# Optimization experiments

Hardware: AMD Instinct MI355X
Metric: run time of the kernel (lower is better)

Reference implementation:

```python
"""Hybrid decoder layer with parallel head groups (Hymba-style integration).

One pre-RMSNorm feeds ONE combined input projection whose columns are split
between two head groups:
  * group A: multi-head latent attention (DeepSeek-V3 style): low-rank query
    latent, low-rank compressed KV latent, decoupled shared rotary key.
  * group B: differential attention (Diff-Transformer style): two softmax maps
    per head, their lambda-weighted difference weights the values, followed by
    per-head RMSNorm scaled by (1 - lambda_init).
Both groups use per-head QK RMS normalisation and causal masking. Head outputs
of both groups are concatenated and sent through ONE output projection, then a
dense SwiGLU FFN sub-layer follows (pre-RMSNorm, residual).

Input : x (BATCH, SEQ, D_MODEL) float32
Output: (BATCH, SEQ, D_MODEL) float32
"""
import math
import jax, jax.numpy as jnp
from jax import lax
import numpy as np

D_MODEL = 2048
BATCH = 4
SEQ = 2048
DEPTH = 1

MIX_WIDTH = D_MODEL
MLA_V = 128
MLA_HEADS = (MIX_WIDTH // 2) // MLA_V
MLA_NOPE = 128
MLA_ROPE = 64
MLA_QK = MLA_NOPE + MLA_ROPE
Q_LORA = D_MODEL // 4
KV_LORA = D_MODEL // 4
DIFF_V = 128
DIFF_HEADS = (MIX_WIDTH - MLA_HEADS * MLA_V) // DIFF_V
DIFF_QK = 64
DIFF_ROT = DIFF_QK // 4
ROPE_THETA = 500000.0
D_FF = -(-8 * D_MODEL // (3 * 256)) * 256
Q_BLOCK = 128
EPS = 1e-6

IN_SPLITS = (Q_LORA, KV_LORA, MLA_ROPE,
             DIFF_HEADS * 2 * DIFF_QK, DIFF_HEADS * 2 * DIFF_QK, DIFF_HEADS * DIFF_V)
IN_COLS = sum(IN_SPLITS)


def rmsnorm(x, g):
    xf = x.astype(jnp.float32)
    y = xf * lax.rsqrt(jnp.mean(xf * xf, axis=-1, keepdims=True) + EPS)
    return (y * g.astype(jnp.float32)).astype(x.dtype)


def rope(x, pos):
    """Non-interleaved rotary on the whole last dim of x: (B, S, ..., r)."""
    r = x.shape[-1]
    half = r // 2
    freqs = 1.0 / (ROPE_THETA ** (jnp.arange(0, r, 2, dtype=jnp.float32) / r))
    ang = pos.astype(jnp.float32)[:, None] * freqs[None, :]
    extra = x.ndim - 3
    ang = ang.reshape((1, ang.shape[0]) + (1,) * extra + (half,))
    cos, sin = jnp.cos(ang), jnp.sin(ang)
    xf = x.astype(jnp.float32)
    x1, x2 = xf[..., :half], xf[..., half:]
    out = jnp.concatenate([x1 * cos - x2 * sin, x2 * cos + x1 * sin], axis=-1)
    return out.astype(x.dtype)


def causal_mask(i, seq):
    qpos = i * Q_BLOCK + jnp.arange(Q_BLOCK)
    return jnp.arange(seq)[None, :] <= qpos[:, None]


def mla_attend(q, k, v):
    """q, k: (B, H, S, MLA_QK); v: (B, H, S, MLA_V) -> (B, S, H*MLA_V)."""
    B, H, S, D = q.shape
    nb = S // Q_BLOCK
    scale = 1.0 / math.sqrt(D)
    qb = q.reshape(B, H, nb, Q_BLOCK, D).transpose(2, 0, 1, 3, 4)

    def one_block(args):
        qi, i = args
        s = jnp.einsum('bhqd,bhkd->bhqk', qi, k).astype(jnp.float32) * scale
        s = jnp.where(causal_mask(i, S)[None, None], s, -jnp.inf)
        p = jax.nn.softmax(s, axis=-1)
        return jnp.einsum('bhqk,bhkd->bhqd', p.astype(v.dtype), v)

    out = lax.map(one_block, (qb, jnp.arange(nb)))
    return out.transpose(1, 0, 3, 2, 4).reshape(B, S, H, v.shape[-1])


def diff_attend(q, k, v, lam):
    """q, k: (B, H, 2, S, DIFF_QK); v: (B, H, S, DIFF_V); lam scalar -> (B,S,H,DIFF_V)."""
    B, H, _, S, D = q.shape
    nb = S // Q_BLOCK
    scale = 1.0 / math.sqrt(D)
    qb = q.reshape(B, H, 2, nb, Q_BLOCK, D).transpose(3, 0, 1, 2, 4, 5)

    def one_block(args):
        qi, i = args
        s = jnp.einsum('bhcqd,bhckd->bhcqk', qi, k).astype(jnp.float32) * scale
        s = jnp.where(causal_mask(i, S)[None, None, None], s, -jnp.inf)
        p = jax.nn.softmax(s, axis=-1)
        a = p[:, :, 0] - lam * p[:, :, 1]
        return jnp.einsum('bhqk,bhkd->bhqd', a.astype(v.dtype), v)

    out = lax.map(one_block, (qb, jnp.arange(nb)))
    return out.transpose(1, 0, 3, 2, 4).reshape(B, S, H, v.shape[-1])


def setup_inputs(seed: int = 0) -> dict:
    key = jax.random.key(seed)
    ks = jax.random.split(key, 24)
    f = jnp.float32

    def nrm(k, shape, fan_in):
        return jax.random.normal(k, shape, f) * (fan_in ** -0.5)

    def gain(k, n):
        return 1.0 + 0.02 * jax.random.normal(k, (DEPTH, n), f)

    return {
        "x": jax.random.normal(ks[0], (BATCH, SEQ, D_MODEL), f),
        "attn_norm": gain(ks[1], D_MODEL),
        "w_in": nrm(ks[2], (DEPTH, D_MODEL, IN_COLS), D_MODEL),
        "q_latent_norm": gain(ks[3], Q_LORA),
        "w_q_up": nrm(ks[4], (DEPTH, Q_LORA, MLA_HEADS * MLA_QK), Q_LORA),
        "kv_latent_norm": gain(ks[5], KV_LORA),
        "w_kv_up": nrm(ks[6], (DEPTH, KV_LORA, MLA_HEADS * (MLA_NOPE + MLA_V)), KV_LORA),
        "mla_q_norm": gain(ks[7], MLA_QK),
        "mla_k_norm": gain(ks[8], MLA_QK),
        "mla_out_norm": gain(ks[9], MLA_V),
        "diff_q_norm": gain(ks[10], DIFF_QK),
        "diff_k_norm": gain(ks[11], DIFF_QK),
        "lambda_q1": 0.1 * jax.random.normal(ks[12], (DEPTH, DIFF_QK), f),
        "lambda_k1": 0.1 * jax.random.normal(ks[13], (DEPTH, DIFF_QK), f),
        "lambda_q2": 0.1 * jax.random.normal(ks[14], (DEPTH, DIFF_QK), f),
        "lambda_k2": 0.1 * jax.random.normal(ks[15], (DEPTH, DIFF_QK), f),
        "diff_out_norm": gain(ks[16], DIFF_V),
        "w_o": nrm(ks[17], (DEPTH, MIX_WIDTH, D_MODEL), MIX_WIDTH),
        "ffn_norm": gain(ks[18], D_MODEL),
        "w_gate": nrm(ks[19], (DEPTH, D_MODEL, D_FF), D_MODEL),
        "w_up": nrm(ks[20], (DEPTH, D_MODEL, D_FF), D_MODEL),
        "w_down": nrm(ks[21], (DEPTH, D_FF, D_MODEL), D_FF),
    }


def reference(x, attn_norm, w_in, q_latent_norm, w_q_up, kv_latent_norm, w_kv_up,
              mla_q_norm, mla_k_norm, mla_out_norm, diff_q_norm, diff_k_norm,
              lambda_q1, lambda_k1, lambda_q2, lambda_k2, diff_out_norm, w_o,
              ffn_norm, w_gate, w_up, w_down):
    B, S, _ = x.shape
    pos = jnp.arange(S, dtype=jnp.int32)
    offs = list(np.cumsum(IN_SPLITS)[:-1])

    for l in range(DEPTH):
        lambda_init = 0.8 - 0.6 * math.exp(-0.3 * l)

        h = rmsnorm(x, attn_norm[l])
        proj = h @ w_in[l]
        c_q, c_kv, k_pe, dq, dk, dv = jnp.split(proj, offs, axis=-1)

        q = (rmsnorm(c_q, q_latent_norm[l]) @ w_q_up[l]).reshape(B, S, MLA_HEADS, MLA_QK)
        kv = (rmsnorm(c_kv, kv_latent_norm[l]) @ w_kv_up[l]).reshape(
            B, S, MLA_HEADS, MLA_NOPE + MLA_V)
        k_nope, v_mla = kv[..., :MLA_NOPE], kv[..., MLA_NOPE:]
        k_pe = jnp.broadcast_to(k_pe[:, :, None, :], (B, S, MLA_HEADS, MLA_ROPE))
        k = jnp.concatenate([k_nope, k_pe], axis=-1)
        q = rmsnorm(q, mla_q_norm[l])
        k = rmsnorm(k, mla_k_norm[l])
        q = jnp.concatenate([q[..., :MLA_NOPE], rope(q[..., MLA_NOPE:], pos)], axis=-1)
        k = jnp.concatenate([k[..., :MLA_NOPE], rope(k[..., MLA_NOPE:], pos)], axis=-1)
        o_mla = mla_attend(q.transpose(0, 2, 1, 3), k.transpose(0, 2, 1, 3),
                           v_mla.transpose(0, 2, 1, 3))
        o_mla = rmsnorm(o_mla, mla_out_norm[l]).reshape(B, S, MLA_HEADS * MLA_V)

        dq = rmsnorm(dq.reshape(B, S, DIFF_HEADS, 2, DIFF_QK), diff_q_norm[l])
        dk = rmsnorm(dk.reshape(B, S, DIFF_HEADS, 2, DIFF_QK), diff_k_norm[l])
        dq = jnp.concatenate([rope(dq[..., :DIFF_ROT], pos), dq[..., DIFF_ROT:]], axis=-1)
        dk = jnp.concatenate([rope(dk[..., :DIFF_ROT], pos), dk[..., DIFF_ROT:]], axis=-1)
        lam = (jnp.exp(jnp.sum(lambda_q1[l].astype(jnp.float32) * lambda_k1[l].astype(jnp.float32)))
               - jnp.exp(jnp.sum(lambda_q2[l].astype(jnp.float32) * lambda_k2[l].astype(jnp.float32)))
               + lambda_init)
        dv = dv.reshape(B, S, DIFF_HEADS, DIFF_V).transpose(0, 2, 1, 3)
        o_diff = diff_attend(dq.transpose(0, 2, 3, 1, 4), dk.transpose(0, 2, 3, 1, 4), dv, lam)
        o_diff = (rmsnorm(o_diff, diff_out_norm[l]) * (1.0 - lambda_init)).astype(x.dtype)
        o_diff = o_diff.reshape(B, S, DIFF_HEADS * DIFF_V)

        x = x + jnp.concatenate([o_mla, o_diff], axis=-1) @ w_o[l]

        h = rmsnorm(x, ffn_norm[l])
        x = x + (jax.nn.silu(h @ w_gate[l]) * (h @ w_up[l])) @ w_down[l]

    return x
```

## Files before the change

### kernel.hip

```cpp
#include <hip/hip_runtime.h>
#include <hip/hip_cooperative_groups.h>
#include <cstdio>
#include <cstdint>
namespace cg = cooperative_groups;
namespace pg8 {
#define PG8_LAS __attribute__((address_space(3)))
typedef unsigned short bf16_t;
typedef short bf16x8 __attribute__((ext_vector_type(8)));
typedef float f32x4 __attribute__((ext_vector_type(4)));
typedef unsigned u32x4 __attribute__((ext_vector_type(4)));
constexpr int BM = 256, BK = 64, HALF = 128, HTB = HALF * BK * 2  , STAGE_BYTES = 8 * HTB, NXCD = 8, WGM = 8;

__host__ __device__ __forceinline__ int lds_byte(int r, int c) { const int st = (r >> 4) * 2 + (c >> 5), rr = r & 15, cc = c & 31, ob = rr * 64 + cc * 2; return st * 1024 + (ob ^ (((ob >> 9) & 1) << 5)); }
__host__ __device__ __forceinline__ void stage_rc(int b, int& R, int& C) { const int st = b / 1024, sb = b % 1024, swz = sb ^ (((sb >> 9) & 1) << 5); R = (st >> 1) * 16 + swz / 64; C = (st & 1) * 32 + (swz % 64) / 2; }
__host__ __device__ __forceinline__ int perm32(int rho) { const int n = rho >> 4, i = rho & 15; return 8 * (i >> 2) + 4 * n + (i & 3); }

struct Unit { int pm, pn; };
struct Gemm { const bf16_t* A; const bf16_t* Bt; int M, N, K; };

struct StaticOrder {
    int nM, nN, nwg, G, c;
    __host__ __device__ void init(int M, int N, int G_, int c_) { nM = M / BM; nN = N / BM; nwg = nM * nN; G = G_; c = c_; }
    __host__ __device__ bool next(int i, Unit& u) const {
        const long L = (long)i * G + c; if (L >= nwg) return false;
// ... 105 lines not shown
            for (int b = 0; b < 2; ++b)
#pragma unroll
                for (int m = 0; m < 4; ++m)
#pragma unroll
                    for (int n = 0; n < 2; ++n) acc[a][b][m][n] = (f32x4){0.f, 0.f, 0.f, 0.f};
        cur = nxt; cA = nA; cB = nB; ++ui;
        if constexpr (ALIGN_EPI) { if (wr == 1) PG8_BAR; }
    }
    PG8_WAIT_V(0);
    if constexpr (!ALIGN_EPI) { if (wr == 0) PG8_BAR; }
    PG8_BAR;
    if constexpr (Epi::AFTER_DRAIN) { E.fused(acc, cur, wr, wc, fr, fq, lds, wid, lane); S.done(cur); }
#undef PG8_SA
#undef PG8_SB
#undef PG8_STAGE
#undef PG8_LDA
#undef PG8_LDB
#undef PG8_MMA
#undef PG8_WAIT_V
#undef PG8_WAIT_L
#undef PG8_BAR
#undef PG8_SCHED
}
}

#ifndef PROBE_REP
#define PROBE_REP -1
#endif
#ifndef MK_ONE_LAUNCH
#define MK_ONE_LAUNCH 1
#endif

namespace mk {
#define LAS __attribute__((address_space(3)))
typedef unsigned short bf16_t;
typedef short bf16x8 __attribute__((ext_vector_type(8)));
typedef float f32x4 __attribute__((ext_vector_type(4)));
typedef float f32x16 __attribute__((ext_vector_type(16)));
typedef unsigned u32x4 __attribute__((ext_vector_type(4)));
typedef unsigned u32x2 __attribute__((ext_vector_type(2)));
using pg8::Unit;
using pg8::cvt_pk_bf16;

constexpr int NWAVES = 8, NTHR = 512;
constexpr int M = 8192, DM = 2048, SEQ = 2048;
constexpr int NPROJ = 4096, PROJ_LD = 2048, DFF = 5632;
constexpr float EPS = 1e-6f;
constexpr float LOG2E = 1.4426950408889634f;
constexpr float LOG2_THETA = 18.931568569324174f;
constexpr float LAMBDA_INIT = 0.2f;

constexpr size_t MiB = 1u << 20;
constexpr size_t WS_CTL = 0;
constexpr size_t WS_WIN = 1 * MiB, WS_WQ = 18 * MiB, WS_WKV = 20 * MiB, WS_WO = 22 * MiB, WS_WGU = 30 * MiB, WS_WD = 74 * MiB;
constexpr size_t WS_VTM = 1 * MiB;
constexpr size_t WS_VTD = 74 * MiB;
constexpr size_t WS_HB = 96 * MiB, WS_PROJ = 128 * MiB, WS_QLAT = 160 * MiB, WS_KVLAT = 168 * MiB, WS_SSQL = 176 * MiB, WS_KPE = 177 * MiB;
constexpr size_t WS_QF = 178 * MiB, WS_KNOPE = 202 * MiB, WS_QD = 218 * MiB, WS_KD = 234 * MiB;
constexpr size_t WS_QM = 96 * MiB, WS_KM = 120 * MiB, WS_AO = 144 * MiB, WS_X1B = 96 * MiB, WS_SSQ = 128 * MiB, WS_HMID = 130 * MiB;
constexpr size_t WS_END = 256 * MiB;
constexpr int LDS_BYTES = 163840;

__device__ unsigned g_ctl[8192];
struct Params { const float* in[22]; float* out; unsigned char* ws; int ph_lo, ph_hi; };

__device__ __forceinline__ float bf2f(unsigned short b) { return __uint_as_float((unsigned)b << 16); }
__device__ __forceinline__ float bflo(unsigned w) { return __uint_as_float(w << 16); }
__device__ __forceinline__ float bfhi(unsigned w) { return __uint_as_float(w & 0xffff0000u); }
__device__ __forceinline__ float wave_sum(float v) {
#pragma unroll
    for (int o = 1; o < 64; o <<= 1) v += __shfl_xor(v, o);
    return v;
}
__device__ __forceinline__ int perm16(int s) { return (s & 3) | ((s & 4) << 1) | ((s & 8) >> 1); }
__device__ __forceinline__ void sincos_ang(float ang, float& s, float& c) {
    double rev = (double)ang * 0.15915494309189535;
    rev -= __builtin_rint(rev);
    const float fr = (float)rev;
    s = __builtin_amdgcn_sinf(fr); c = __builtin_amdgcn_cosf(fr);
}
__device__ __forceinline__ float rope_freq(int i, int r) { return exp2f(-(float)(2 * i) / (float)r * LOG2_THETA); }

__device__ __forceinline__ u32x4 pack8(const f32x4& a, const f32x4& b) {
    u32x4 w; w.x = cvt_pk_bf16(a[0], a[1]); w.y = cvt_pk_bf16(a[2], a[3]); w.z = cvt_pk_bf16(b[0], b[1]); w.w = cvt_pk_bf16(b[2], b[3]); return w;
}
__device__ __forceinline__ bf16_t f2bf1(float v) { return (bf16_t)(cvt_pk_bf16(v, v) & 0xffffu); }

__device__ __forceinline__ void store_v(bf16_t* v, int bh, int d0, int r, const f32x4& a, const f32x4& b) {
    *(u32x4*)(v + ((size_t)bh * 2048 + (r & 2047)) * 128 + d0) = pack8(a, b);
}

struct EpiProj {
    static constexpr bool PERM = true, AFTER_DRAIN = false;
    bf16_t* qlat; bf16_t* kvlat; float* ssql; bf16_t* proj; bf16_t* vtd;
    __device__ __forceinline__ void operator()(const f32x4 (&acc)[2][2][4][2], const Unit& u, int wr, int wc, int fr, int fq) const {
        const int row0 = u.pm * 256 + wr * 64 + fr;
        if (u.pn < 4) {
            bf16_t* dst = (u.pn < 2) ? qlat : kvlat; const int t2 = u.pn & 1, lat = u.pn >> 1, col0 = t2 * 256 + wc * 32 + 8 * fq;
#pragma unroll
            for (int ai = 0; ai < 2; ++ai)
#pragma unroll
                for (int m = 0; m < 4; ++m) { const int r = row0 + ai * 128 + m * 16; bf16_t* rowp = dst + (size_t)r * 512 + col0; float sq = 0.f;
#pragma unroll
                    for (int bj = 0; bj < 2; ++bj) { const f32x4 v0 = acc[ai][bj][m][0], v1 = acc[ai][bj][m][1]; *(u32x4*)(rowp + bj * 128) = pack8(v0, v1);
                        sq += (v0[0] * v0[0] + v0[1] * v0[1]) + (v0[2] * v0[2] + v0[3] * v0[3]) + (v1[0] * v1[0] + v1[1] * v1[1]) + (v1[2] * v1[2] + v1[3] * v1[3]); }
                    sq += __shfl_xor(sq, 16); sq += __shfl_xor(sq, 32);
                    if (fq == 0) ssql[(size_t)r * 16 + lat * 8 + t2 * 4 + wc] = sq; }
// ... 73 lines not shown
                        u32x2 w; w.x = cvt_pk_bf16(v[0], v[1]); w.y = cvt_pk_bf16(v[2], v[3]); *(u32x2*)(x1b + o2) = w; }
                s += __shfl_xor(s, 16); s += __shfl_xor(s, 32);
                if (fq == 0) ssq[(size_t)r * 32 + u.pn * 4 + wc] = s; }
        }
    }
};
struct EpiGateUp {
    static constexpr bool PERM = true, AFTER_DRAIN = false;
    const float* ssq; bf16_t* hmid;
    __device__ __forceinline__ void operator()(const f32x4 (&acc)[2][2][4][2], const Unit& u, int wr, int wc, int fr, int fq) const {
        const int row0 = u.pm * 256 + wr * 64 + fr, col0 = u.pn * 128 + wc * 32 + 8 * fq;
        f32x4 sv[8][2];
#pragma unroll
        for (int k = 0; k < 8; ++k) { const f32x4* sp = (const f32x4*)(ssq + (size_t)(row0 + (k >> 2) * 128 + (k & 3) * 16) * 32) + 2 * fq; sv[k][0] = sp[0]; sv[k][1] = sp[1]; }
        float r2[8];
#pragma unroll
        for (int k = 0; k < 8; ++k) { float s = ((sv[k][0][0] + sv[k][0][1]) + (sv[k][0][2] + sv[k][0][3])) + ((sv[k][1][0] + sv[k][1][1]) + (sv[k][1][2] + sv[k][1][3]));
            s += __shfl_xor(s, 16); s += __shfl_xor(s, 32); r2[k] = 1.0f / sqrtf(s * (1.0f / DM) + EPS); }
#pragma unroll
        for (int ai = 0; ai < 2; ++ai)
#pragma unroll
            for (int m = 0; m < 4; ++m) { const int r = row0 + ai * 128 + m * 16; const float rr = r2[ai * 4 + m];
                f32x4 hv[2];
#pragma unroll
                for (int n = 0; n < 2; ++n)
#pragma unroll
                    for (int e = 0; e < 4; ++e) { const float g = acc[ai][0][m][n][e] * rr, up = acc[ai][1][m][n][e] * rr;
                        const float sg = g * __builtin_amdgcn_rcpf(1.0f + __builtin_amdgcn_exp2f(-g * LOG2E)); hv[n][e] = sg * up; }
                *(u32x4*)(hmid + (size_t)r * DFF + col0) = pack8(hv[0], hv[1]); }
    }
};
struct EpiDown {
    static constexpr bool PERM = false, AFTER_DRAIN = false;
    const bf16_t* x1b; float* out;
    __device__ __forceinline__ void operator()(const f32x4 (&acc)[2][2][4][2], const Unit& u, int wr, int wc, int fr, int fq) const {
        const int row0 = u.pm * 256 + wr * 64 + fr, col0 = u.pn * 256 + wc * 32 + 4 * fq;
#pragma unroll
        for (int ai = 0; ai < 2; ++ai) {
            u32x2 xv[4][2][2];
#pragma unroll
            for (int m = 0; m < 4; ++m)
#pragma unroll
                for (int bj = 0; bj < 2; ++bj)
#pragma unroll
                    for (int n = 0; n < 2; ++n) xv[m][bj][n] = *(const u32x2*)(x1b + (size_t)(row0 + ai * 128 + m * 16) * DM + col0 + bj * 128 + n * 16);
#pragma unroll
            for (int m = 0; m < 4; ++m)
#pragma unroll
                for (int bj = 0; bj < 2; ++bj)
#pragma unroll
                    for (int n = 0; n < 2; ++n) { const u32x2 w = xv[m][bj][n]; const f32x4 r = {bflo(w.x), bfhi(w.x), bflo(w.y), bfhi(w.y)};
                        *(f32x4*)(out + (size_t)(row0 + ai * 128 + m * 16) * DM + col0 + bj * 128 + n * 16) = r + acc[ai][bj][m][n]; }
        }
    }
};

struct TItem { const float* src; const float* gain; bf16_t* dst; int ldw, K; bool zero; };
__device__ __forceinline__ TItem p0_item(const Params& p, unsigned char* ws, int it) {
    constexpr int I_IN = 32 * 65, I_Q = 8 * 24, I_KV = 8 * 32, I_O = 32 * 32, I_GU = 32 * 176;
    TItem t; t.gain = nullptr; t.zero = false; int r = it;
    if (r < I_IN) { const int kb = r / 65, nb = r % 65; const int nd = nb * 64; const int ns = nd < 1024 ? nd : (nd < 4096 ? nd + 64 : 1024);
        t.src = p.in[2] + (size_t)(kb * 64) * 4160 + ns; t.ldw = 4160; t.dst = (bf16_t*)(ws + WS_WIN) + (size_t)nd * 2048 + kb * 64; t.K = 2048; return t; } r -= I_IN;
    if (r < I_Q) { const int kb = r / 24, nb = r % 24; t.src = p.in[4] + (size_t)(kb * 64) * 1536 + nb * 64; t.ldw = 1536; t.gain = p.in[3] + kb * 64; t.dst = (bf16_t*)(ws + WS_WQ) + (size_t)(nb * 64) * 512 + kb * 64; t.K = 512; return t; } r -= I_Q;
    if (r < I_KV) { const int kb = r / 32, nb = r % 32; t.src = p.in[6] + (size_t)(kb * 64) * 2048 + nb * 64; t.ldw = 2048; t.gain = p.in[5] + kb * 64; t.dst = (bf16_t*)(ws + WS_WKV) + (size_t)(nb * 64) * 512 + kb * 64; t.K = 512; return t; } r -= I_KV;
    if (r < I_O) { const int kb = r / 32, nb = r % 32; t.src = p.in[17] + (size_t)(kb * 64) * 2048 + nb * 64; t.ldw = 2048; t.dst = (bf16_t*)(ws + WS_WO) + (size_t)(nb * 64) * 2048 + kb * 64; t.K = 2048; return t; } r -= I_O;
    if (r < I_GU) { const int kb = r / 176, nb = r % 176; const int nd = nb * 64; const int tt = nd >> 8, bj = (nd >> 7) & 1, j = nd & 127;
        t.src = (bj ? p.in[20] : p.in[19]) + (size_t)(kb * 64) * DFF + tt * 128 + j; t.ldw = DFF; t.gain = p.in[18] + kb * 64;
        t.dst = (bf16_t*)(ws + WS_WGU) + (size_t)nd * 2048 + kb * 64; t.K = 2048; return t; } r -= I_GU;
    { const int kb = r / 32, nb = r % 32; t.src = p.in[21] + (size_t)(kb * 64) * 2048 + nb * 64; t.ldw = 2048; t.dst = (bf16_t*)(ws + WS_WD) + (size_t)(nb * 64) * DFF + kb * 64; t.K = DFF; return t; }
}
constexpr int P0_NITEMS = 32 * 65 + 8 * 24 + 8 * 32 + 32 * 32 + 32 * 176 + 88 * 32, P0_ITEMS_WD = 88 * 32, P0_ITEMS_EARLY = 32 * 65 + 8 * 24 + 8 * 32, P0_ITEMS_MID = 32 * 32 + 32 * 176;
static_assert(P0_ITEMS_MID == 416 * 16 && P0_ITEMS_EARLY + P0_ITEMS_MID + P0_ITEMS_WD == P0_NITEMS, "conversion item split");
__device__ __forceinline__ void p0_convert(const Params& p, LAS unsigned char* lds, int it0, int NITEMS, int gw, int NGW, int wave, int lane) {
    unsigned char* ws = p.ws;
    LAS float* scr = (LAS float*)(lds + wave * 16640);
    const int ksub = lane >> 4, n4 = (lane & 15) * 4;
    f32x4 v[16];
#define P0_LOAD(T) do { const float* sp_ = (T).src + (size_t)ksub * (T).ldw + n4; \
        _Pragma("unroll") for (int i = 0; i < 16; ++i) v[i] = *(const f32x4*)(sp_ + (size_t)(4 * i) * (T).ldw); } while (0)
    int it = it0 + gw; TItem cur;
    if (it < NITEMS) { cur = p0_item(p, ws, it); P0_LOAD(cur); }
    while (it < NITEMS) {
        if (cur.gain) {
#pragma unroll
            for (int i = 0; i < 16; ++i) v[i] = v[i] * cur.gain[4 * i + ksub];
        }
#pragma unroll
        for (int i = 0; i < 16; ++i) { LAS float* d = scr + (4 * i + ksub) * 65 + n4; d[0] = v[i][0]; d[1] = v[i][1]; d[2] = v[i][2]; d[3] = v[i][3]; }
        const int itn = it + NGW; TItem nxt = cur;
        if (itn < NITEMS) { nxt = p0_item(p, ws, itn); P0_LOAD(nxt); }
        asm volatile("s_waitcnt lgkmcnt(0)" ::: "memory");
        const int c = lane & 7;
#pragma unroll
        for (int j = 0; j < 8; ++j) { const int n = (lane >> 3) + 8 * j; const LAS float* s = scr + (8 * c) * 65 + n;
            u32x4 o; o.x = cvt_pk_bf16(s[0 * 65], s[1 * 65]); o.y = cvt_pk_bf16(s[2 * 65], s[3 * 65]); o.z = cvt_pk_bf16(s[4 * 65], s[5 * 65]); o.w = cvt_pk_bf16(s[6 * 65], s[7 * 65]);
            *(u32x4*)(cur.dst + (size_t)n * cur.K + 8 * c) = o; }
        asm volatile("s_waitcnt lgkmcnt(0)" ::: "memory");
        it = itn; cur = nxt;
    }
#undef P0_LOAD
}
__device__ __forceinline__ void phase0(const Params& p, LAS unsigned char* lds, int gw, int NGW, int wave, int lane) {
    unsigned char* ws = p.ws;
    p0_convert(p, lds, 0, P0_ITEMS_EARLY, gw, NGW, wave, lane);
    const float* x = p.in[0]; const float* g = p.in[1]; bf16_t* hb = (bf16_t*)(ws + WS_HB);
    f32x4 v[8], vn[8];
// ... 122 lines not shown
      for (int j = 0; j < 8; ++j) fn[8 + j] = t[j] * rn;
      unpack8(r0, t);
#pragma unroll
      for (int j = 0; j < 8; ++j) fr[j] = t[j] * rr; }
    float ss = 0.f;
#pragma unroll
    for (int j = 0; j < 16; ++j) ss += fn[j] * fn[j];
#pragma unroll
    for (int j = 0; j < 8; ++j) ss += fr[j] * fr[j];
    ss += __shfl_xor(ss, 1); ss += __shfl_xor(ss, 2); ss += __shfl_xor(ss, 4);
    const float rs = 1.0f / sqrtf(ss * (1.0f / 192.0f) + EPS);
#pragma unroll
    for (int j = 0; j < 16; ++j) fn[j] = fn[j] * rs * gn[j];
    float ro[8];
#pragma unroll
    for (int j = 0; j < 8; ++j) { const float v = fr[j] * rs * gr[j]; const float pv = __shfl_xor(v, 4); ro[j] = v * cs[j] + pv * sns[j]; }
    { float t[8];
#pragma unroll
      for (int j = 0; j < 8; ++j) t[j] = fn[j];
      *(u32x4*)(o + sub * 16) = pack8f(t);
#pragma unroll
      for (int j = 0; j < 8; ++j) t[j] = fn[8 + j];
      *(u32x4*)(o + sub * 16 + 8) = pack8f(t); }
    *(u32x4*)(o + 128 + sub * 8) = pack8f(ro);
}
__device__ __forceinline__ void phase4(const Params& p, int gw, int NGW, int lane) {
    unsigned char* ws = p.ws;
    const bf16_t* qf = (const bf16_t*)(ws + WS_QF); const bf16_t* knope = (const bf16_t*)(ws + WS_KNOPE); const bf16_t* kpe = (const bf16_t*)(ws + WS_KPE);
    bf16_t* qm = (bf16_t*)(ws + WS_QM); bf16_t* km = (bf16_t*)(ws + WS_KM);
    const int h = lane >> 3, sub = lane & 7;
    const float qscale = LOG2E / sqrtf(192.0f), sgn = sub < 4 ? -1.0f : 1.0f;
    float gqn[16], gkn[16], gqr[8], gkr[8], frq[8];
#pragma unroll
    for (int j = 0; j < 16; ++j) { gqn[j] = p.in[7][sub * 16 + j] * qscale; gkn[j] = p.in[8][sub * 16 + j]; }
#pragma unroll
    for (int j = 0; j < 8; ++j) { gqr[j] = p.in[7][128 + sub * 8 + j] * qscale; gkr[j] = p.in[8][128 + sub * 8 + j]; frq[j] = rope_freq((sub * 8 + j) & 31, 64); }
    for (int m = gw; m < M; m += NGW) {
        const int b = m >> 11, sp = m & 2047;
        const bf16_t* q0 = qf + (size_t)m * 1536 + h * 192; const bf16_t* k0 = knope + (size_t)m * 1024 + h * 128 + sub * 16;
        const u32x4 qa = *(const u32x4*)(q0 + sub * 16), qb = *(const u32x4*)(q0 + sub * 16 + 8), qc = *(const u32x4*)(q0 + 128 + sub * 8);
        const u32x4 ka = *(const u32x4*)(k0), kb = *(const u32x4*)(k0 + 8), kc = *(const u32x4*)(kpe + (size_t)m * 64 + sub * 8);
        const float* sq = (const float*)(ws + WS_SSQL) + (size_t)m * 16; const float rq = latent_rs(sq), rkv = latent_rs(sq + 8);
        float sns[8], cs[8];
#pragma unroll
        for (int j = 0; j < 8; ++j) { float sv; sincos_ang((float)sp * frq[j], sv, cs[j]); sns[j] = sv * sgn; }
        const size_t off = ((size_t)((b * 8 + h) * SEQ + sp)) * 192;
        mla_row(qa, qb, qc, rq, rq, gqn, gqr, sns, cs, qm + off, sub);
        mla_row(ka, kb, kc, rkv, 1.0f, gkn, gkr, sns, cs, km + off, sub);
    }
}

#define MFMA32(a, b, c) __builtin_amdgcn_mfma_f32_32x32x16_bf16((a), (b), (c), 0, 0, 0)
typedef short s16x4 __attribute__((ext_vector_type(4)));
__device__ __forceinline__ s16x4 vtr(const LAS unsigned char* p) { return __builtin_bit_cast(s16x4, __builtin_amdgcn_ds_read_tr16_b64_v4i16((LAS s16x4*)p)); }
template <int DQK>
__device__ __forceinline__ void attn_pass(f32x16 (&o)[4], const bf16_t* Qh, const bf16_t* Kh, const bf16_t* Vth, int q0, LAS unsigned char* lds, int tid, int w, int lane) {
    constexpr int KSTR = DQK * 2 + 16, VSTR = 320, NKC = (64 * DQK * 2 / 16) / NTHR, CPR = DQK / 8, KB = 64 * KSTR, VB = 64 * VSTR;
    static_assert(NKC * NTHR * 16 == 64 * DQK * 2, "K tile chunks");
    constexpr bool PIPE = false; constexpr int KA = PIPE ? 1 : 0;
    constexpr int QKB = (DQK == 64) ? 4 : 2, PVB = (DQK == 64) ? 2 : 1;
    constexpr float THR = 8.0f;
    LAS unsigned char* Ks = lds; LAS unsigned char* Vs = lds + 2 * KB;
    const int r32 = lane & 31, h = lane >> 5;
    bf16x8 qf[DQK / 16];
    { const bf16_t* qrow = Qh + (size_t)(q0 + 32 * w + r32) * DQK + 8 * h;
#pragma unroll
      for (int d0 = 0; d0 < DQK / 16; ++d0) qf[d0] = *(const bf16x8*)(qrow + 16 * d0); }
    float m_run = -INFINITY, l_lane = 0.f;
#pragma unroll
    for (int db = 0; db < 4; ++db)
#pragma unroll
        for (int i = 0; i < 16; ++i) o[db][i] = 0.f;
    const int NT = (q0 + 256) >> 6, tmax = (q0 >> 6) + (w >> 1);
    const int qg = q0 + 32 * w + r32;
    u32x4 kreg[NKC], vreg[2];
#define ATT_LDK(R, t) do { _Pragma("unroll") for (int j = 0; j < NKC; ++j) R[j] = ((const u32x4*)(Kh + (size_t)(t) * 64 * DQK))[tid + NTHR * j]; } while (0)
#define ATT_LDV(t) do { _Pragma("unroll") for (int j = 0; j < 2; ++j) vreg[j] = ((const u32x4*)(Vth + (size_t)(t) * 64 * 128))[tid + NTHR * j]; } while (0)
#define ATT_STK(R, buf) do { _Pragma("unroll") for (int j = 0; j < NKC; ++j) { const int c = tid + NTHR * j; *(LAS u32x4*)(Ks + (buf) * KB + (c / CPR) * KSTR + (c % CPR) * 16) = R[j]; } } while (0)
#define ATT_STV(buf) do { _Pragma("unroll") for (int j = 0; j < 2; ++j) { const int c = tid + NTHR * j; *(LAS u32x4*)(Vs + (buf) * VB + (c >> 4) * VSTR + (c & 15) * 16) = vreg[j]; } } while (0)
#define ATT_QK(P0, P1, buf) do { \
        _Pragma("unroll") for (int i = 0; i < 16; ++i) { P0[i] = 0.f; P1[i] = 0.f; } \
        const LAS unsigned char* ka = Ks + (buf) * KB + r32 * KSTR + h * 16; \
        _Pragma("unroll") for (int g0 = 0; g0 < DQK / 16; g0 += QKB) {         \
            bf16x8 fa[QKB], fb[QKB]; \
            _Pragma("unroll") for (int d = 0; d < QKB; ++d) { fa[d] = *(const LAS bf16x8*)(ka + (g0 + d) * 32); fb[d] = *(const LAS bf16x8*)(ka + 32 * KSTR + (g0 + d) * 32); } \
            _Pragma("unroll") for (int d = 0; d < QKB; ++d) { P0 = MFMA32(fa[d], qf[g0 + d], P0); P1 = MFMA32(fb[d], qf[g0 + d], P1); } \
            __builtin_amdgcn_sched_group_barrier(0x100, 2 * QKB, 0); __builtin_amdgcn_sched_group_barrier(0x008, 2 * QKB, 0); } } while (0)
#define ATT_SMPV(P0, P1, t, buf) do { \
        if ((t) == tmax) { const int kb = 64 * (t) + 4 * h; \
            _Pragma("unroll") for (int i = 0; i < 16; ++i) { const int kv = kb + (i & 3) + 8 * (i >> 2); if (kv > qg) P0[i] = -INFINITY; if (kv + 32 > qg) P1[i] = -INFINITY; } } \
        float mx = fmaxf(P0[0], P1[0]); \
        _Pragma("unroll") for (int i = 1; i < 16; ++i) mx = fmaxf(mx, fmaxf(P0[i], P1[i])); \
        mx = fmaxf(mx, __shfl_xor(mx, 32)); \
        const bool need = mx > m_run + THR; \
        if (__builtin_amdgcn_ballot_w64(need) != 0ull) { \
            const float mnew = need ? mx : m_run, alpha = __builtin_amdgcn_exp2f(m_run - mnew); m_run = mnew; l_lane *= alpha; \
            _Pragma("unroll") for (int db = 0; db < 4; ++db) _Pragma("unroll") for (int i = 0; i < 16; ++i) o[db][i] *= alpha; } \
        float rs = 0.f; \
        _Pragma("unroll") for (int i = 0; i < 16; ++i) { P0[i] = __builtin_amdgcn_exp2f(P0[i] - m_run); P1[i] = __builtin_amdgcn_exp2f(P1[i] - m_run); rs += P0[i] + P1[i]; } \
        l_lane += rs; \
        bf16x8 pb[4]; \
        { u32x4 t0, t1, t2, t3; \
          t0.x = cvt_pk_bf16(P0[0], P0[1]); t0.y = cvt_pk_bf16(P0[2], P0[3]); t0.z = cvt_pk_bf16(P0[4], P0[5]); t0.w = cvt_pk_bf16(P0[6], P0[7]); \
          t1.x = cvt_pk_bf16(P0[8], P0[9]); t1.y = cvt_pk_bf16(P0[10], P0[11]); t1.z = cvt_pk_bf16(P0[12], P0[13]); t1.w = cvt_pk_bf16(P0[14], P0[15]); \
          t2.x = cvt_pk_bf16(P1[0], P1[1]); t2.y = cvt_pk_bf16(P1[2], P1[3]); t2.z = cvt_pk_bf16(P1[4], P1[5]); t2.w = cvt_pk_bf16(P1[6], P1[7]); \
          t3.x = cvt_pk_bf16(P1[8], P1[9]); t3.y = cvt_pk_bf16(P1[10], P1[11]); t3.z = cvt_pk_bf16(P1[12], P1[13]); t3.w = cvt_pk_bf16(P1[14], P1[15]); \
          pb[0] = __builtin_bit_cast(bf16x8, t0); pb[1] = __builtin_bit_cast(bf16x8, t1); pb[2] = __builtin_bit_cast(bf16x8, t2); pb[3] = __builtin_bit_cast(bf16x8, t3); } \
        const LAS unsigned char* va = Vs + (buf) * VB + (4 * h + ((lane & 15) >> 2)) * VSTR + ((lane >> 4) & 1) * 32 + (lane & 3) * 8; \
        _Pragma("unroll") for (int dp = 0; dp < 4; dp += PVB) { \
            s16x4 lo[PVB][4], hi[PVB][4]; \
            _Pragma("unroll") for (int d2 = 0; d2 < PVB; ++d2) _Pragma("unroll") for (int ks = 0; ks < 4; ++ks) { lo[d2][ks] = vtr(va + (dp + d2) * 64 + (ks * 16) * VSTR); hi[d2][ks] = vtr(va + (dp + d2) * 64 + (ks * 16 + 8) * VSTR); } \
            _Pragma("unroll") for (int ks = 0; ks < 4; ++ks) _Pragma("unroll") for (int d2 = 0; d2 < PVB; ++d2) { \
                const bf16x8 a = (bf16x8){lo[d2][ks][0], lo[d2][ks][1], lo[d2][ks][2], lo[d2][ks][3], hi[d2][ks][0], hi[d2][ks][1], hi[d2][ks][2], hi[d2][ks][3]}; o[dp + d2] = MFMA32(a, pb[ks], o[dp + d2]); } \
            __builtin_amdgcn_sched_group_barrier(0x100, 8 * PVB, 0); __builtin_amdgcn_sched_group_barrier(0x008, 4 * PVB, 0); } } while (0)
#define ATT_ITER(C0, C1, N0, N1, tt, B, NB) do { \
        __syncthreads(); \
        if constexpr (PIPE) { if ((tt) + 2 < NT) ATT_STK(kreg, B); } else { if ((tt) + 1 < NT) ATT_STK(kreg, NB); } \
        if ((tt) + 1 < NT) ATT_STV(NB); \
        if ((tt) + 2 + KA < NT) ATT_LDK(kreg, (tt) + 2 + KA); \
        if ((tt) + 2 < NT) ATT_LDV((tt) + 2); \
        if constexpr (PIPE) { if ((tt) + 1 <= tmax) ATT_QK(N0, N1, NB); if ((tt) <= tmax) ATT_SMPV(C0, C1, tt, B); } \
        else { if ((tt) <= tmax) { ATT_QK(C0, C1, B); ATT_SMPV(C0, C1, tt, B); } } } while (0)
    f32x16 pA0, pA1, pB0, pB1;
    if constexpr (PIPE) {
        u32x4 kreg2[NKC];
        ATT_LDK(kreg, 0); ATT_LDV(0); ATT_LDK(kreg2, 1);
        __syncthreads();
        ATT_STK(kreg, 0); ATT_STV(0); ATT_STK(kreg2, 1);
        ATT_LDK(kreg, 2); ATT_LDV(1);
        __syncthreads();
        ATT_QK(pA0, pA1, 0);
        for (int t = 0; t < NT; t += 2) {
            ATT_ITER(pA0, pA1, pB0, pB1, t, 0, 1);
            ATT_ITER(pB0, pB1, pA0, pA1, t + 1, 1, 0);
        }
    } else {
        u32x4 kreg2[NKC], vreg2[2];
        ATT_LDK(kreg, 0); ATT_LDV(0);
        ATT_LDK(kreg2, 1);
#pragma unroll
        for (int j = 0; j < 2; ++j) vreg2[j] = ((const u32x4*)(Vth + (size_t)64 * 128))[tid + NTHR * j];
        __syncthreads();
        ATT_STK(kreg, 0); ATT_STV(0);
#pragma unroll
        for (int j = 0; j < NKC; ++j) kreg[j] = kreg2[j];
#pragma unroll
// ... 133 lines not shown
            __builtin_amdgcn_fence(__ATOMIC_RELEASE, "agent");
            asm volatile("s_waitcnt vmcnt(0)" ::: "memory");
            const unsigned og = xb_add(&bar[XB_TOP], 1u);
            const unsigned tg = og / nx;
            if (og + 1u == (tg + 1u) * nx) xb_add(&bar[XB_TOPGEN], 1u);
            else XB_SPIN(xb_ld(&bar[XB_TOPGEN]) == tg, bar);
            __builtin_amdgcn_fence(__ATOMIC_ACQUIRE, "agent");
            xb_add(&bar[XB_XGEN(b.x)], 1u);
            asm volatile("s_waitcnt vmcnt(0)" ::: "memory");
        } else {
            XB_SPIN(xb_ld(&bar[XB_XGEN(b.x)]) == gen, bar);
            __builtin_amdgcn_fence(__ATOMIC_ACQUIRE, "agent");
            asm volatile("s_waitcnt vmcnt(0)" ::: "memory");
        }
    }
    __syncthreads();
}

__global__ void __launch_bounds__(NTHR, 2) fwd_kernel(Params p) {
    extern __shared__ __attribute__((aligned(16))) unsigned char lds_raw[];
    LAS unsigned char* lds = (LAS unsigned char*)lds_raw;
    const int tid = threadIdx.x, lane = tid & 63, wave = __builtin_amdgcn_readfirstlane(tid >> 6);
    const int G = gridDim.x, bx = blockIdx.x;
    const int gw = bx * NWAVES + wave, NGW = G * NWAVES;
    unsigned char* ws = p.ws;
    unsigned* ctl = MK_ONE_LAUNCH ? g_ctl : (unsigned*)(ws + WS_CTL);
    const int lo = p.ph_lo, hi = p.ph_hi;
    volatile LAS unsigned* bst = (volatile LAS unsigned*)(lds + 163808);
    if (tid == 0) { bst[0] = 0u; bst[1] = 0u; }
    __syncthreads();
    XcdBarrier bar; bar.bar = ctl + 1024; bar.x = 0; bar.st = bst;
    if (hi > lo) bar = xcd_barrier_post(ctl + 1024, bst);
    if (hi > 1000) cg::this_grid().sync();
#define IN(k) (lo <= (k) && (k) < hi)
#define SEAM(k) do { if (IN(k) && IN((k) + 1)) { xcd_barrier(bar); } } while (0)
    if (IN(0)) { if (bx == 0 && tid == 0) { ctl[0] = 0u; ctl[64] = 0u; }
#if PROBE_REP == 0
        phase0(p, lds, gw, NGW, wave, lane); xcd_barrier(bar);
#endif
        phase0(p, lds, gw, NGW, wave, lane); }
    SEAM(0);
    if (IN(1)) {
        pg8::Gemm g{(const bf16_t*)(ws + WS_HB), (const bf16_t*)(ws + WS_WIN), M, NPROJ, 2048}; pg8::StaticOrder S; S.init(M, NPROJ, G, bx);
        EpiProj E{(bf16_t*)(ws + WS_QLAT), (bf16_t*)(ws + WS_KVLAT), (float*)(ws + WS_SSQL), (bf16_t*)(ws + WS_PROJ), (bf16_t*)(ws + WS_VTD)};
        pg8::gemm_phase<EpiProj, pg8::StaticOrder, true, true>(lds, g, S, E);
#if PROBE_REP == 1
        xcd_barrier(bar); pg8::gemm_phase<EpiProj, pg8::StaticOrder, true, true>(lds, g, S, E);
#endif
    }
    SEAM(1);
    if (IN(3)) {
        p3_pre(p, lds, bx, G, tid, wave, lane);
        __syncthreads();
        { pg8::Gemm g{(const bf16_t*)(ws + WS_QLAT), (const bf16_t*)(ws + WS_WQ), M, 1536, 512}; pg8::StaticOrder S; S.init(M, 1536, G, bx);
          EpiPlain E{(bf16_t*)(ws + WS_QF), 1536};
          pg8::gemm_phase<EpiPlain, pg8::StaticOrder, true, true>(lds, g, S, E); }
        __syncthreads();
        { pg8::Gemm g{(const bf16_t*)(ws + WS_KVLAT), (const bf16_t*)(ws + WS_WKV), M, 2048, 512}; pg8::StaticOrder S; S.init(M, 2048, G, bx);
          EpiKv E{(bf16_t*)(ws + WS_KNOPE), (bf16_t*)(ws + WS_VTM), (const float*)(ws + WS_SSQL)};
          pg8::gemm_phase<EpiKv, pg8::StaticOrder, true, true>(lds, g, S, E); }
    }
#if PROBE_REP == 3
    xcd_barrier(bar);
    if (IN(3)) {
        p3_pre(p, lds, bx, G, tid, wave, lane);
        __syncthreads();
        { pg8::Gemm g{(const bf16_t*)(ws + WS_QLAT), (const bf16_t*)(ws + WS_WQ), M, 1536, 512}; pg8::StaticOrder S; S.init(M, 1536, G, bx);
          EpiPlain E{(bf16_t*)(ws + WS_QF), 1536};
          pg8::gemm_phase<EpiPlain, pg8::StaticOrder, true, true>(lds, g, S, E); }
        __syncthreads();
        { pg8::Gemm g{(const bf16_t*)(ws + WS_KVLAT), (const bf16_t*)(ws + WS_WKV), M, 2048, 512}; pg8::StaticOrder S; S.init(M, 2048, G, bx);
          EpiKv E{(bf16_t*)(ws + WS_KNOPE), (bf16_t*)(ws + WS_VTM), (const float*)(ws + WS_SSQL)};
          pg8::gemm_phase<EpiKv, pg8::StaticOrder, true, true>(lds, g, S, E); }
    }
#endif
#if PROBE_REP == 33
    xcd_barrier(bar);
    if (IN(3)) {
        __syncthreads();
        { pg8::Gemm g{(const bf16_t*)(ws + WS_QLAT), (const bf16_t*)(ws + WS_WQ), M, 1536, 512}; pg8::StaticOrder S; S.init(M, 1536, G, bx);
          EpiPlain E{(bf16_t*)(ws + WS_QF), 1536};
          pg8::gemm_phase<EpiPlain, pg8::StaticOrder, true, true>(lds, g, S, E); }
        __syncthreads();
        { pg8::Gemm g{(const bf16_t*)(ws + WS_KVLAT), (const bf16_t*)(ws + WS_WKV), M, 2048, 512}; pg8::StaticOrder S; S.init(M, 2048, G, bx);
          EpiKv E{(bf16_t*)(ws + WS_KNOPE), (bf16_t*)(ws + WS_VTM), (const float*)(ws + WS_SSQL)};
          pg8::gemm_phase<EpiKv, pg8::StaticOrder, true, true>(lds, g, S, E); }
    }
#endif
    SEAM(3);
    if (IN(4)) phase4(p, gw, NGW, lane);
#if PROBE_REP == 4
    xcd_barrier(bar); phase4(p, gw, NGW, lane);
#endif
#if PROBE_REP == 99
    for (int rep = 0; rep < 10; ++rep) xcd_barrier(bar);
#endif
    SEAM(4);
    if (IN(5)) phase5(p, lds, ctl, tid, wave, lane);
#if PROBE_REP == 5
    xcd_barrier(bar); phase5(p, lds, ctl + 64, tid, wave, lane);
#endif
    SEAM(5);
    if (IN(6)) {
        pg8::Gemm g{(const bf16_t*)(ws + WS_AO), (const bf16_t*)(ws + WS_WO), M, DM, 2048}; pg8::StaticOrder S; S.init(M, DM, G, bx);
        EpiWo E{p.in[0], p.out, (bf16_t*)(ws + WS_X1B), (float*)(ws + WS_SSQ)};
        pg8::gemm_phase<EpiWo, pg8::StaticOrder, true, true>(lds, g, S, E);
#if PROBE_REP == 6
        xcd_barrier(bar); pg8::gemm_phase<EpiWo, pg8::StaticOrder, true, true>(lds, g, S, E);
#endif
    }
    SEAM(6);
    if (IN(7)) {
        pg8::Gemm g{(const bf16_t*)(ws + WS_X1B), (const bf16_t*)(ws + WS_WGU), M, 2 * DFF, 2048}; pg8::StaticOrder S; S.init(M, 2 * DFF, G, bx);
// ... 64 lines not shown
```

Measured before the change: 943.6 us.

## Merge Q and KV up-projection GEMMs into one stacked GEMM phase; tweak attention max

Two separate up-projection GEMMs (q latent→1536 and kv latent→2048) are replaced by a single stacked GEMM. The weights are made contiguous in the workspace and the A operand spans the adjacent QLAT/KVLAT buffers as a 2M-row matrix. A custom tile order enumerates the 192+256 tiles, and a combined epilogue dispatches to the right one, removing one sync and the tail imbalance between the phases. Separately, the attention softmax row-max uses v_max3 via inline asm, and an s_nop padding with a register dependency is inserted after the QK MFMAs, presumably to satisfy MFMA result hazards or steer scheduling.

```diff
diff --git a/kernel.hip b/kernel.hip
--- a/kernel.hip
+++ b/kernel.hip
@@ -181,7 +181,7 @@
 
 constexpr size_t MiB = 1u << 20;
 constexpr size_t WS_CTL = 0;
-constexpr size_t WS_WIN = 1 * MiB, WS_WQ = 18 * MiB, WS_WKV = 20 * MiB, WS_WO = 22 * MiB, WS_WGU = 30 * MiB, WS_WD = 74 * MiB;
+constexpr size_t WS_WIN = 1 * MiB, WS_WQ = 18 * MiB, WS_WKV = 18 * MiB + 1536 * 1024, WS_WO = 22 * MiB, WS_WGU = 30 * MiB, WS_WD = 74 * MiB;
 constexpr size_t WS_VTM = 1 * MiB;
 constexpr size_t WS_VTD = 74 * MiB;
 constexpr size_t WS_HB = 96 * MiB, WS_PROJ = 128 * MiB, WS_QLAT = 160 * MiB, WS_KVLAT = 168 * MiB, WS_SSQL = 176 * MiB, WS_KPE = 177 * MiB;
@@ -361,6 +361,27 @@
                     for (int n = 0; n < 2; ++n) { const u32x2 w = xv[m][bj][n]; const f32x4 r = {bflo(w.x), bfhi(w.x), bflo(w.y), bfhi(w.y)};
                         *(f32x4*)(out + (size_t)(row0 + ai * 128 + m * 16) * DM + col0 + bj * 128 + n * 16) = r + acc[ai][bj][m][n]; }
         }
+    }
+};
+
+struct StackedOrder {
+    int G, c;
+    __device__ __forceinline__ bool next(int i, Unit& u) const {
+        const long L = (long)i * G + c; if (L >= 448) return false;
+        pg8::StaticOrder t; t.G = 1; t.c = 0;
+        if (L < 256) { t.nM = 32; t.nN = 8; t.nwg = 256; t.next((int)L, u); u.pm += 32; u.pn += 6; }
+        else { t.nM = 32; t.nN = 6; t.nwg = 192; t.next((int)L - 256, u); }
+        return true;
+    }
+    __device__ __forceinline__ void a_ready(const Unit&) const {}
+    __device__ __forceinline__ void done(const Unit&) const {}
+};
+struct EpiQKv {
+    static constexpr bool PERM = true, AFTER_DRAIN = false;
+    EpiPlain q; EpiKv kv;
+    __device__ __forceinline__ void operator()(const f32x4 (&acc)[2][2][4][2], const Unit& u, int wr, int wc, int fr, int fq) const {
+        if (u.pn < 6) q(acc, u, wr, wc, fr, fq);
+        else { Unit v; v.pm = u.pm - 32; v.pn = u.pn - 6; kv(acc, v, wr, wc, fr, fq); }
     }
 };
 
@@ -589,6 +610,7 @@
 
 #define MFMA32(a, b, c) __builtin_amdgcn_mfma_f32_32x32x16_bf16((a), (b), (c), 0, 0, 0)
 typedef short s16x4 __attribute__((ext_vector_type(4)));
+__device__ __forceinline__ float max3f(float a, float b, float c) { float r; asm("v_max3_f32 %0, %1, %2, %3" : "=v"(r) : "v"(a), "v"(b), "v"(c)); return r; }
 __device__ __forceinline__ s16x4 vtr(const LAS unsigned char* p) { return __builtin_bit_cast(s16x4, __builtin_amdgcn_ds_read_tr16_b64_v4i16((LAS s16x4*)p)); }
 template <int DQK>
 __device__ __forceinline__ void attn_pass(f32x16 (&o)[4], const bf16_t* Qh, const bf16_t* Kh, const bf16_t* Vth, int q0, LAS unsigned char* lds, int tid, int w, int lane) {
@@ -622,13 +644,15 @@
             bf16x8 fa[QKB], fb[QKB]; \
             _Pragma("unroll") for (int d = 0; d < QKB; ++d) { fa[d] = *(const LAS bf16x8*)(ka + (g0 + d) * 32); fb[d] = *(const LAS bf16x8*)(ka + 32 * KSTR + (g0 + d) * 32); } \
             _Pragma("unroll") for (int d = 0; d < QKB; ++d) { P0 = MFMA32(fa[d], qf[g0 + d], P0); P1 = MFMA32(fb[d], qf[g0 + d], P1); } \
-            __builtin_amdgcn_sched_group_barrier(0x100, 2 * QKB, 0); __builtin_amdgcn_sched_group_barrier(0x008, 2 * QKB, 0); } } while (0)
+            __builtin_amdgcn_sched_group_barrier(0x100, 2 * QKB, 0); __builtin_amdgcn_sched_group_barrier(0x008, 2 * QKB, 0); } \
+        asm volatile("s_nop 15\n\ts_nop 7" : "+v"(P0), "+v"(P1)); } while (0)
 #define ATT_SMPV(P0, P1, t, buf) do { \
         if ((t) == tmax) { const int kb = 64 * (t) + 4 * h; \
             _Pragma("unroll") for (int i = 0; i < 16; ++i) { const int kv = kb + (i & 3) + 8 * (i >> 2); if (kv > qg) P0[i] = -INFINITY; if (kv + 32 > qg) P1[i] = -INFINITY; } } \
-        float mx = fmaxf(P0[0], P1[0]); \
-        _Pragma("unroll") for (int i = 1; i < 16; ++i) mx = fmaxf(mx, fmaxf(P0[i], P1[i])); \
-        mx = fmaxf(mx, __shfl_xor(mx, 32)); \
+        float mxa = max3f(P0[0], P0[1], P1[0]), mxb = max3f(P0[2], P0[3], P1[1]); mxa = max3f(mxa, P1[2], P1[3]); \
+        _Pragma("unroll") for (int i = 4; i < 16; i += 4) { mxa = max3f(mxa, P0[i], P0[i + 1]); mxb = max3f(mxb, P0[i + 2], P0[i + 3]); mxa = max3f(mxa, P1[i], P1[i + 1]); mxb = max3f(mxb, P1[i + 2], P1[i + 3]); } \
+        float mx = max3f(mxa, mxb, mxb); \
+        mx = max3f(mx, __shfl_xor(mx, 32), mx); \
         const bool need = mx > m_run + THR; \
         if (__builtin_amdgcn_ballot_w64(need) != 0ull) { \
             const float mnew = need ? mx : m_run, alpha = __builtin_amdgcn_exp2f(m_run - mnew); m_run = mnew; l_lane *= alpha; \
@@ -868,13 +892,9 @@
     if (IN(3)) {
         p3_pre(p, lds, bx, G, tid, wave, lane);
         __syncthreads();
-        { pg8::Gemm g{(const bf16_t*)(ws + WS_QLAT), (const bf16_t*)(ws + WS_WQ), M, 1536, 512}; pg8::StaticOrder S; S.init(M, 1536, G, bx);
-          EpiPlain E{(bf16_t*)(ws + WS_QF), 1536};
-          pg8::gemm_phase<EpiPlain, pg8::StaticOrder, true, true>(lds, g, S, E); }
-        __syncthreads();
-        { pg8::Gemm g{(const bf16_t*)(ws + WS_KVLAT), (const bf16_t*)(ws + WS_WKV), M, 2048, 512}; pg8::StaticOrder S; S.init(M, 2048, G, bx);
-          EpiKv E{(bf16_t*)(ws + WS_KNOPE), (bf16_t*)(ws + WS_VTM), (const float*)(ws + WS_SSQL)};
-          pg8::gemm_phase<EpiKv, pg8::StaticOrder, true, true>(lds, g, S, E); }
+        { pg8::Gemm g{(const bf16_t*)(ws + WS_QLAT), (const bf16_t*)(ws + WS_WQ), 2 * M, 3584, 512}; StackedOrder S{G, bx};
+          EpiQKv E{EpiPlain{(bf16_t*)(ws + WS_QF), 1536}, EpiKv{(bf16_t*)(ws + WS_KNOPE), (bf16_t*)(ws + WS_VTM), (const float*)(ws + WS_SSQL)}};
+          pg8::gemm_phase<EpiQKv, StackedOrder, true, true>(lds, g, S, E); }
     }
 #if PROBE_REP == 3
     xcd_barrier(bar);
```

After: 940.5 us. Within noise of the previous version (-0.3%).
